# Performance work log

Measured on AMD Instinct MI355X. Metric: run time of the kernel, lower is better.

## Reference

```python
import numpy as np
import jax
import jax.numpy as jnp
from jax import lax

D_MODEL = 1024
BATCH = 32
SEQ = 2048
DEPTH = 4

N_MIXERS = 4
PLE_DIM = 256
D_FF = 4 * D_MODEL
NORM_EPS = 1e-6

A_HEADS = 8
A_DV = D_MODEL // A_HEADS
A_DQK = A_DV // 2
A_CHUNK = 128
A_SPLITS = (A_HEADS * A_DQK, A_HEADS * A_DQK, D_MODEL, D_MODEL, A_HEADS, A_HEADS)

B_HEADS = 8
B_DK = 128
B_DV = D_MODEL // B_HEADS
B_FDIM = B_HEADS * B_DK
B_CHUNK = 16
B_SPLITS = (B_FDIM, B_FDIM, D_MODEL, D_MODEL)

C_HALF = 2 * D_MODEL
C_GROUPS = 8
C_GROUP_W = C_HALF // C_GROUPS
C_CHUNK = 128

D_RNN = D_MODEL
D_BLOCK_W = 256
D_BLOCKS = D_RNN // D_BLOCK_W
D_CONV = 4
RG_C = 8.0


def _rmsnorm(x, gain):
    x32 = x.astype(jnp.float32)
    y = x32 * lax.rsqrt(jnp.mean(x32 * x32, axis=-1, keepdims=True) + NORM_EPS)
    return (y * gain.astype(jnp.float32)).astype(x.dtype)


def _split(z, sizes):
    idx = np.cumsum(sizes)[:-1].tolist()
    return jnp.split(z, idx, axis=-1)


def _to_chunks(t, size):
    b, s, h = t.shape[:3]
    t = t.reshape((b, s // size, size, h) + t.shape[3:])
    return jnp.transpose(t, (1, 0, 3, 2) + tuple(range(4, t.ndim)))


def _from_chunks(t):
    t = jnp.transpose(t, (1, 0, 3, 2) + tuple(range(4, t.ndim)))
    b, nc, size, h = t.shape[:4]
    return t.reshape((b, nc * size, h) + t.shape[4:])


def _mlstm_chunkwise(q, k, v, log_i, log_f):
    bsz, _, nh, dk = q.shape
    dv = v.shape[-1]
    L = A_CHUNK
    mask = jnp.tril(jnp.ones((L, L), dtype=bool))

    def step(carry, inp):
        c_st, n_st, m_st = carry
        qc, kc, vc, ic, fc = inp
        b = jnp.cumsum(fc, axis=-1)
        inter = b + m_st[..., None]
        dmat = jnp.where(mask, b[..., :, None] - b[..., None, :] + ic[..., None, :], -jnp.inf)
        m_t = jnp.maximum(inter, jnp.max(dmat, axis=-1))
        s = jnp.einsum('bhtd,bhsd->bhts', qc, kc) * jnp.exp(dmat - m_t[..., None])
        w_inter = jnp.exp(inter - m_t)
        num = jnp.einsum('bhts,bhsv->bhtv', s, vc) + w_inter[..., None] * jnp.einsum('bhtd,bhdv->bhtv', qc, c_st)
        den = jnp.sum(s, axis=-1) + w_inter * jnp.einsum('bhtd,bhd->bht', qc, n_st)
        out = num / jnp.maximum(jnp.abs(den), jnp.exp(-m_t))[..., None]
        b_last = b[..., -1]
        tail = b_last[..., None] - b + ic
        m_new = jnp.maximum(b_last + m_st, jnp.max(tail, axis=-1))
        decay = jnp.exp(b_last + m_st - m_new)
        wk = jnp.exp(tail - m_new[..., None])
        c_new = decay[..., None, None] * c_st + jnp.einsum('bhs,bhsd,bhsv->bhdv', wk, kc, vc)
        n_new = decay[..., None] * n_st + jnp.einsum('bhs,bhsd->bhd', wk, kc)
        return (c_new, n_new, m_new), out

    init = (jnp.zeros((bsz, nh, dk, dv), jnp.float32),
            jnp.zeros((bsz, nh, dk), jnp.float32),
            jnp.zeros((bsz, nh), jnp.float32))
    xs = (_to_chunks(q, L), _to_chunks(k, L), _to_chunks(v, L), _to_chunks(log_i, L), _to_chunks(log_f, L))
    _, out = lax.scan(step, init, xs)
    return _from_chunks(out)


def _mlstm_mixer(x, w_in, ig_bias, fg_bias, head_gain, w_out):
    bsz, s, _ = x.shape
    f32 = jnp.float32
    q, k, v, o, ig, fg = _split(x @ w_in, A_SPLITS)
    q = q.reshape(bsz, s, A_HEADS, A_DQK).astype(f32) * (A_DQK ** -0.5)
    k = k.reshape(bsz, s, A_HEADS, A_DQK).astype(f32)
    v = v.reshape(bsz, s, A_HEADS, A_DV).astype(f32)
    log_i = ig.astype(f32) + ig_bias.astype(f32)
    log_f = jax.nn.log_sigmoid(fg.astype(f32) + fg_bias.astype(f32))
    hcell = _rmsnorm(_mlstm_chunkwise(q, k, v, log_i, log_f), head_gain)
    y = jax.nn.sigmoid(o.astype(f32)) * hcell.reshape(bsz, s, D_MODEL)
    return y.astype(x.dtype) @ w_out


def _hgrn2_chunkwise(q, k, v, log_f):
    bsz, _, nh, dk = q.shape
    dv = v.shape[-1]
    L = B_CHUNK
    mask = jnp.tril(jnp.ones((L, L), dtype=bool))[:, :, None]

    def step(s_st, inp):
        qc, kc, vc, gc = inp
        g = jnp.cumsum(gc, axis=-2)
        decay = jnp.exp(jnp.where(mask, g[..., :, None, :] - g[..., None, :, :], -jnp.inf))
        attn = jnp.einsum('bhtc,bhsc,bhtsc->bhts', qc, kc, decay)
        out = jnp.einsum('bhts,bhsv->bhtv', attn, vc) + jnp.einsum('bhtc,bhcv->bhtv', qc * jnp.exp(g), s_st)
        g_last = g[..., -1:, :]
        s_new = (jnp.exp(g_last[..., 0, :])[..., None] * s_st
                 + jnp.einsum('bhsc,bhsv->bhcv', kc * jnp.exp(g_last - g), vc))
        return s_new, out

    init = jnp.zeros((bsz, nh, dk, dv), jnp.float32)
    xs = (_to_chunks(q, L), _to_chunks(k, L), _to_chunks(v, L), _to_chunks(log_f, L))
    _, out = lax.scan(step, init, xs)
    return _from_chunks(out)


def _hgrn2_mixer(x, w_in, lower_bound, head_gain, w_out):
    bsz, s, _ = x.shape
    f32 = jnp.float32
    q, fz, i_in, g = _split(x @ w_in, B_SPLITS)
    fz = fz.astype(f32)
    lb = lower_bound.astype(f32)
    log_f = jnp.logaddexp(jnp.log(lb), jnp.log1p(-lb) + jax.nn.log_sigmoid(fz))
    key = (1.0 - lb) * jax.nn.sigmoid(-fz)
    shp = (bsz, s, B_HEADS, B_DK)
    o = _hgrn2_chunkwise(q.astype(f32).reshape(shp), key.reshape(shp),
                         i_in.astype(f32).reshape(bsz, s, B_HEADS, B_DV), log_f.reshape(shp))
    o = _rmsnorm(o, head_gain).reshape(bsz, s, D_MODEL) * jax.nn.silu(g.astype(f32))
    return o.astype(x.dtype) @ w_out


def _gmlp_mixer(x, w_in, ln_gain, ln_bias, w_s, b_s, w_out):
    bsz, s, _ = x.shape
    f32 = jnp.float32
    u, v = jnp.split(jax.nn.gelu(x @ w_in), 2, axis=-1)
    v32 = v.astype(f32)
    mu = jnp.mean(v32, axis=-1, keepdims=True)
    var = jnp.mean(jnp.square(v32 - mu), axis=-1, keepdims=True)
    v32 = (v32 - mu) * lax.rsqrt(var + NORM_EPS) * ln_gain.astype(f32) + ln_bias.astype(f32)
    vc = v32.reshape(bsz, s // C_CHUNK, C_CHUNK, C_GROUPS, C_GROUP_W)
    w_causal = jnp.tril(w_s.astype(f32))
    vm = jnp.einsum('gts,bnsgc->bntgc', w_causal, vc) + b_s.astype(f32).T[:, :, None]
    y = u.astype(f32) * vm.reshape(bsz, s, C_HALF)
    return y.astype(x.dtype) @ w_out


def _linrec_combine(e1, e2):
    a1, b1 = e1
    a2, b2 = e2
    return a1 * a2, a2 * b1 + b2


def _rglru_mixer(x, w_in, conv_w, conv_b, w_a, b_a, w_x, b_x, lam, w_out):
    bsz, s, _ = x.shape
    f32 = jnp.float32
    gate_br, xb = jnp.split(x @ w_in, 2, axis=-1)
    xb = lax.conv_general_dilated(xb, conv_w[:, None, :], window_strides=(1,), padding=[(D_CONV - 1, 0)],
                                  dimension_numbers=('NWC', 'WIO', 'NWC'), feature_group_count=D_RNN) + conv_b
    xg = xb.astype(f32).reshape(bsz, s, D_BLOCKS, D_BLOCK_W)
    r = jax.nn.sigmoid(jnp.einsum('bsnc,ncd->bsnd', xg, w_a.astype(f32)).reshape(bsz, s, D_RNN) + b_a.astype(f32))
    ig = jax.nn.sigmoid(jnp.einsum('bsnc,ncd->bsnd', xg, w_x.astype(f32)).reshape(bsz, s, D_RNN) + b_x.astype(f32))
    log_a = -RG_C * r * jax.nn.softplus(-lam.astype(f32))
    a = jnp.exp(log_a)
    beta = jnp.sqrt(-jnp.expm1(2.0 * log_a)) * (ig * xg.reshape(bsz, s, D_RNN))
    _, hseq = lax.associative_scan(_linrec_combine, (a, beta), axis=1)
    y = hseq * jax.nn.gelu(gate_br.astype(f32))
    return y.astype(x.dtype) @ w_out


def _sqrelu_mlp(x, w_up, w_down):
    return jnp.square(jax.nn.relu(x @ w_up)) @ w_down


def setup_inputs(seed: int = 0) -> dict:
    key = jax.random.key(seed)
    keys = iter(jax.random.split(key, 48))

    def nrm(shape, scale):
        return scale * jax.random.normal(next(keys), shape, jnp.float32)

    def gain(shape):
        return 1.0 + nrm(shape, 0.05)

    n_a, n_b, n_c, n_d = [len(range(m, DEPTH, N_MIXERS)) for m in range(N_MIXERS)]
    d = D_MODEL
    u = jax.random.uniform(next(keys), (n_d, D_RNN), jnp.float32, 0.9, 0.999)
    a0 = u ** (1.0 / RG_C)
    return {
        'x': nrm((BATCH, SEQ, d), 1.0),
        'p': nrm((DEPTH, BATCH, SEQ, PLE_DIM), 1.0),
        'norm_gains': gain((DEPTH, 5, d)),
        'mlp_w_up': nrm((DEPTH, d, D_FF), d ** -0.5),
        'mlp_w_down': nrm((DEPTH, D_FF, d), D_FF ** -0.5),
        'ple_w_up': nrm((DEPTH, PLE_DIM, d), PLE_DIM ** -0.5),
        'ple_w_gate': nrm((DEPTH, d, d), d ** -0.5),
        'a_w_in': nrm((n_a, d, sum(A_SPLITS)), d ** -0.5),
        'a_ig_bias': nrm((n_a, A_HEADS), 0.1),
        'a_fg_bias': jnp.linspace(3.0, 6.0, A_HEADS, dtype=jnp.float32) + nrm((n_a, A_HEADS), 0.1),
        'a_head_gain': gain((n_a, A_HEADS, A_DV)),
        'a_w_out': nrm((n_a, A_HEADS * A_DV, d), (A_HEADS * A_DV) ** -0.5),
        'b_w_in': nrm((n_b, d, sum(B_SPLITS)), d ** -0.5),
        'b_lower_bound': 1.0 + nrm((DEPTH, B_FDIM), 0.1),
        'b_head_gain': gain((n_b, B_HEADS, B_DV)),
        'b_w_out': nrm((n_b, B_HEADS * B_DV, d), (B_HEADS * B_DV) ** -0.5),
        'c_w_in': nrm((n_c, d, 2 * C_HALF), d ** -0.5),
        'c_ln_gain': gain((n_c, C_HALF)),
        'c_ln_bias': nrm((n_c, C_HALF), 0.02),
        'c_spatial_w': nrm((n_c, C_GROUPS, C_CHUNK, C_CHUNK), C_CHUNK ** -0.5),
        'c_spatial_b': 1.0 + nrm((n_c, C_GROUPS, C_CHUNK), 0.02),
        'c_w_out': nrm((n_c, C_HALF, d), C_HALF ** -0.5),
        'd_w_in': nrm((n_d, d, 2 * D_RNN), d ** -0.5),
        'd_conv_w': nrm((n_d, D_CONV, D_RNN), D_CONV ** -0.5),
        'd_conv_b': nrm((n_d, D_RNN), 0.02),
        'd_w_a': nrm((n_d, D_BLOCKS, D_BLOCK_W, D_BLOCK_W), D_BLOCK_W ** -0.5),
        'd_b_a': nrm((n_d, D_RNN), 0.02),
        'd_w_x': nrm((n_d, D_BLOCKS, D_BLOCK_W, D_BLOCK_W), D_BLOCK_W ** -0.5),
        'd_b_x': nrm((n_d, D_RNN), 0.02),
        'd_lambda': jnp.log(a0) - jnp.log1p(-a0),
        'd_w_out': nrm((n_d, D_RNN, d), D_RNN ** -0.5),
    }


def reference(x, p, norm_gains, mlp_w_up, mlp_w_down, ple_w_up, ple_w_gate,
              a_w_in, a_ig_bias, a_fg_bias, a_head_gain, a_w_out,
              b_w_in, b_lower_bound, b_head_gain, b_w_out,
              c_w_in, c_ln_gain, c_ln_bias, c_spatial_w, c_spatial_b, c_w_out,
              d_w_in, d_conv_w, d_conv_b, d_w_a, d_b_a, d_w_x, d_b_x, d_lambda, d_w_out):
    lb = jnp.cumsum(jax.nn.softmax(b_lower_bound.astype(jnp.float32), axis=0), axis=0)
    lb = lb - lb[0]
    h = x
    for i in range(DEPTH):
        kind, j = i % N_MIXERS, i // N_MIXERS
        hn = _rmsnorm(h, norm_gains[i, 0])
        if kind == 0:
            y = _mlstm_mixer(hn, a_w_in[j], a_ig_bias[j], a_fg_bias[j], a_head_gain[j], a_w_out[j])
        elif kind == 1:
            y = _hgrn2_mixer(hn, b_w_in[j], lb[i], b_head_gain[j], b_w_out[j])
        elif kind == 2:
            y = _gmlp_mixer(hn, c_w_in[j], c_ln_gain[j], c_ln_bias[j], c_spatial_w[j], c_spatial_b[j], c_w_out[j])
        else:
            y = _rglru_mixer(hn, d_w_in[j], d_conv_w[j], d_conv_b[j], d_w_a[j], d_b_a[j],
                             d_w_x[j], d_b_x[j], d_lambda[j], d_w_out[j])
# ... rest of the reference not shown
```

## Files before the change

### kernel.hip

```cpp
#include <hip/hip_runtime.h>
#include <hip/hip_cooperative_groups.h>
#include <cstdio>
namespace cg = cooperative_groups;

#ifndef ONE_LAUNCH
#define ONE_LAUNCH 1
#endif

#define LAS __attribute__((address_space(3)))
typedef unsigned short bf16_t;
typedef short bf16x8 __attribute__((ext_vector_type(8)));
typedef short s16x4 __attribute__((ext_vector_type(4)));
typedef float f32x4 __attribute__((ext_vector_type(4)));
typedef float f32x2 __attribute__((ext_vector_type(2)));
typedef unsigned u32x4 __attribute__((ext_vector_type(4)));
typedef unsigned u32x2 __attribute__((ext_vector_type(2)));

constexpr int MTOK = 65536, DM = 1024, SEQL = 2048;
constexpr float EPS = 1e-6f;
constexpr int NTHREADS = 512;
constexpr int LDS_BYTES = 147456;

constexpr size_t W_UP = 4096ull * 1024, W_DN = 1024ull * 4096, W_G = 1024ull * 1024, W_PU = 1024ull * 256;
constexpr size_t LW = W_UP + W_DN + W_G + W_PU;
// ... 391 lines not shown
    else if (j == 21) { t.src = P->in[I_COUT]; t.lds = 1024; t.K = 2048; t.nvalid = 1024; npad = 1024; t.dst = W + OFF_C_OUT; }
    else if (j == 22) { t.src = P->in[I_DIN]; t.lds = 2048; t.K = 1024; t.nvalid = 2048; npad = 2048; t.dst = W + OFF_D_IN; }
    else if (j == 23) { t.src = P->in[I_DOUT]; t.lds = 1024; t.K = 1024; t.nvalid = 1024; npad = 1024; t.dst = W + OFF_D_OUT; }
    else { const int q = j - 24, blk = q >> 2, pn = (q >> 1) & 1, which = q & 1;
        t.src = (which ? P->in[I_DWX] : P->in[I_DWA]) + (size_t)blk * 65536 + pn * 128; t.lds = 256; t.K = 256; t.nvalid = 128; npad = 128;
        t.dst = W + OFF_D_G + (size_t)blk * 512 * 256 + (size_t)(pn * 256 + which * 128) * 256; }
    t.ldd = t.K; t.ntn = npad / 64; t.t0 = (t.K / 64) * t.ntn;
    return t;
}
constexpr int NTJOBS = 40;
__device__ __forceinline__ void prep_phase(KP P, LAS unsigned char* lds) {
    const int tid = opaque_tid();
    LAS int* tstart = (LAS int*)(lds + 32768);
    LAS float* tile = (LAS float*)lds;
    if (tid == 0) { int s = 0; for (int j = 0; j < NTJOBS; ++j) { tstart[j] = s; s += make_tjob(P, j).t0; } tstart[NTJOBS] = s; }
    __syncthreads();
    const int total = tstart[NTJOBS];
    for (int gt = blockIdx.x; gt < total; gt += gridDim.x) {
        int j = 0; while (tstart[j + 1] <= gt) ++j;
        const TJob t = make_tjob(P, j);
        const int lt = gt - tstart[j]; const int kt = lt / t.ntn, ntile = lt - kt * t.ntn; const int k0 = kt * 64, n0 = ntile * 64;
        { const int kk = tid >> 4, nn = (tid & 15) * 4;
#pragma unroll
            for (int i = 0; i < 2; ++i) { const int k = kk + 32 * i; f32x4 v = (f32x4){0.f, 0.f, 0.f, 0.f};
                if (n0 + nn < t.nvalid) v = *(const f32x4*)(t.src + (size_t)(k0 + k) * t.lds + n0 + nn);
                tile[k * 65 + nn] = v[0]; tile[k * 65 + nn + 1] = v[1]; tile[k * 65 + nn + 2] = v[2]; tile[k * 65 + nn + 3] = v[3]; } }
        __syncthreads();
        { const int n = tid >> 3, k8 = (tid & 7) * 8; float v[8];
#pragma unroll
            for (int e = 0; e < 8; ++e) v[e] = tile[(k8 + e) * 65 + n];
            u32x4 w; w.x = pk2(v[0], v[1]); w.y = pk2(v[2], v[3]); w.z = pk2(v[4], v[5]); w.w = pk2(v[6], v[7]);
            *(u32x4*)(t.dst + (size_t)(n0 + n) * t.ldd + k0 + k8) = w; }
        __syncthreads();
    }
    { bf16_t* Wsb = (bf16_t*)(P->ws + WS_W) + OFF_C_WS; const float* sw = P->in[I_CSW];
        for (int i = blockIdx.x * NTHREADS + tid; i < 8 * 128 * 128; i += gridDim.x * NTHREADS) { const int s = i & 127, t = (i >> 7) & 127; Wsb[i] = f2bf(s <= t ? sw[i] : 0.f); } }
    if (blockIdx.x == 0) { float* lb = (float*)(P->ws + WS_LB); const float* s = P->in[I_BLB];
        for (int c = tid; c < 1024; c += NTHREADS) { const float a0 = s[c], a1 = s[1024 + c], a2 = s[2048 + c], a3 = s[3072 + c]; const float mx = fmaxf(fmaxf(a0, a1), fmaxf(a2, a3));
            const float e0 = __expf(a0 - mx), e1 = __expf(a1 - mx), e2 = __expf(a2 - mx), e3 = __expf(a3 - mx); lb[c] = e1 * fast_rcp(e0 + e1 + e2 + e3);
            lb[1024 + c] = -8.0f * __logf(1.0f + __expf(-P->in[I_DLAM][c])); } }
    rowpass(P->in[I_X], nullptr, nullptr, nullptr, nullptr, nullptr, P->in[I_NG], (bf16_t*)(P->ws + WS_HN), 1, nullptr, nullptr, nullptr, nullptr, (float*)(P->ws + WS_LB + 512 * 1024));
}

__device__ __forceinline__ float incl_scan_sum(float v, int lane) {
#pragma unroll
    for (int d = 1; d < 64; d <<= 1) { const float t = __shfl_up(v, d); if (lane >= d) v += t; }
    return v;
}
__device__ __forceinline__ float incl_scan_max(float v, int lane) {
#pragma unroll
    for (int d = 1; d < 64; d <<= 1) { const float t = __shfl_up(v, d); if (lane >= d) v = fmaxf(v, t); }
    return v;
}
#define LDS_BARRIER() do { asm volatile("s_waitcnt lgkmcnt(0)" ::: "memory"); __builtin_amdgcn_s_barrier(); asm volatile("" ::: "memory"); } while (0)
__device__ __forceinline__ void mlstm_core(KP P, LAS unsigned char* lds) {
    const int tid = opaque_tid(), w = __builtin_amdgcn_readfirstlane(tid >> 6), lane = tid & 63, fr = lane & 15, fq = lane >> 4;
    const bf16_t* z = (const bf16_t*)(P->ws + WS_Z); const float* gate = (const float*)(P->ws + WS_GATE); bf16_t* yout = (bf16_t*)(P->ws + WS_YP);
    constexpr int PQ = 160, PV = 320, PP = 288, PC = 160;
    LAS unsigned char* Qs = lds; LAS unsigned char* Ks = lds + 20480; LAS unsigned char* Vs = lds + 40960; LAS unsigned char* Ps = lds + 81920; LAS unsigned char* Cb = lds + 118784;
    LAS float* fa = (LAS float*)(lds + 141824); LAS float* fM = fa + 128; LAS float* fb = fa + 256; LAS float* fwk = fa + 384;
    for (int unit = blockIdx.x; unit < 256; unit += gridDim.x) {
        const int b = unit >> 3, h = unit & 7;
        const float ib = P->in[I_AIB][h], fbias = P->in[I_AFB][h];
        __syncthreads();
        for (int i = tid; i < 144 * 80 / 2; i += NTHREADS) ((LAS unsigned*)Cb)[i] = 0u;
        if (tid < 128) { LAS unsigned* vp = (LAS unsigned*)(Vs + tid * PV + 256); unsigned zz, one; asm volatile("v_mov_b32 %0, 0" : "=v"(zz)); asm volatile("v_mov_b32 %0, 0x3f80" : "=v"(one)); vp[0] = one;
#pragma unroll
            for (int i = 1; i < 16; ++i) vp[i] = zz; }
        f32x4 st[5];
#pragma unroll
        for (int i = 0; i < 5; ++i) st[i] = (f32x4){0.f, 0.f, 0.f, 0.f};
        float m_state = 0.f;
        u32x4 nq[2], nk[2], nv[4]; float nig = 0.f, nfg = 0.f;
        { const size_t r0 = (size_t)b * SEQL;
#pragma unroll
            for (int i = 0; i < 2; ++i) { const int idx = tid + i * 512, row = idx >> 3, pc = idx & 7;
                nq[i] = *(const u32x4*)(z + (r0 + row) * 3072 + h * 64 + pc * 8); nk[i] = *(const u32x4*)(z + (r0 + row) * 3072 + 512 + h * 64 + pc * 8); }
#pragma unroll
            for (int i = 0; i < 4; ++i) { const int idx = tid + i * 512, row = idx >> 4, pc = idx & 15; nv[i] = *(const u32x4*)(z + (r0 + row) * 3072 + 1024 + h * 128 + pc * 8); }
            if (tid < 128) { nig = gate[(r0 + tid) * 16 + h]; nfg = gate[(r0 + tid) * 16 + 8 + h]; } }
        for (int chunk = 0; chunk < 16; ++chunk) {
            const size_t r0 = (size_t)b * SEQL + chunk * 128;
#pragma unroll
            for (int i = 0; i < 2; ++i) { const int idx = tid + i * 512, row = idx >> 3, pc = idx & 7;
                u32x4 q = nq[i];
                q.x = pk2(bflo(q.x) * 0.125f, bfhi(q.x) * 0.125f); q.y = pk2(bflo(q.y) * 0.125f, bfhi(q.y) * 0.125f); q.z = pk2(bflo(q.z) * 0.125f, bfhi(q.z) * 0.125f); q.w = pk2(bflo(q.w) * 0.125f, bfhi(q.w) * 0.125f);
                *(LAS u32x4*)(Qs + row * PQ + pc * 16) = q;
                *(LAS u32x4*)(Ks + row * PQ + pc * 16) = nk[i]; }
#pragma unroll
            for (int i = 0; i < 4; ++i) { const int idx = tid + i * 512, row = idx >> 4, pc = idx & 15;
                *(LAS u32x4*)(Vs + row * PV + pc * 16) = nv[i]; }
            if (tid < 128) { const float ig = nig, fg = nfg;
                const float xf = fg + fbias; const float lf = fminf(xf, 0.f) - __logf(1.0f + __expf(-fabsf(xf)));
                fa[tid] = ig + ib; fb[tid] = lf; }
            if (chunk + 1 < 16) { const size_t r1 = r0 + 128;
#pragma unroll
                for (int i = 0; i < 2; ++i) { const int idx = tid + i * 512, row = idx >> 3, pc = idx & 7;
                    nq[i] = *(const u32x4*)(z + (r1 + row) * 3072 + h * 64 + pc * 8); nk[i] = *(const u32x4*)(z + (r1 + row) * 3072 + 512 + h * 64 + pc * 8); }
#pragma unroll
                for (int i = 0; i < 4; ++i) { const int idx = tid + i * 512, row = idx >> 4, pc = idx & 15; nv[i] = *(const u32x4*)(z + (r1 + row) * 3072 + 1024 + h * 128 + pc * 8); }
                if (tid < 128) { nig = gate[(r1 + tid) * 16 + h]; nfg = gate[(r1 + tid) * 16 + 8 + h]; } }
            LDS_BARRIER();
            if (w == 0) {
                const float lf0 = fb[lane], lf1 = fb[64 + lane], li0 = fa[lane], li1 = fa[64 + lane];
                const float c0 = incl_scan_sum(lf0, lane); const float tot0 = __shfl(c0, 63); const float c1 = incl_scan_sum(lf1, lane) + tot0;
                const float a0 = li0 - c0, a1 = li1 - c1;
                const float p0 = incl_scan_max(a0, lane); const float pt = __shfl(p0, 63); const float p1 = fmaxf(incl_scan_max(a1, lane), pt);
                const float M0 = fmaxf(m_state, p0), M1 = fmaxf(m_state, p1);
                const float Ml = __shfl(M1, 63);
                fa[lane] = a0; fa[64 + lane] = a1; fM[lane] = M0; fM[64 + lane] = M1; fb[lane] = c0; fb[64 + lane] = c1;
                fwk[lane] = __expf(a0 - Ml); fwk[64 + lane] = __expf(a1 - Ml);
            }
            LDS_BARRIER();
            const float Mlast = fM[127], blast = fb[127];
            const int t = 16 * w + fr;
            const float Mt = fM[t], bt = fb[t];
            const float winter = __expf(m_state - Mt);
            u32x2 ogv[8];
#pragma unroll
            for (int n = 0; n < 8; ++n) ogv[n] = *(const u32x2*)(z + (r0 + t) * 3072 + 2048 + h * 128 + 16 * n + fq * 4);
            bf16x8 qf[2];
            qf[0] = ldk(Qs + t * PQ + fq * 16); qf[1] = ldk(Qs + t * PQ + 64 + fq * 16);
            for (int n = 0; n <= (w | 1); ++n) {
                f32x4 a = (f32x4){0.f, 0.f, 0.f, 0.f};
                if (n <= w) {
                    const bf16x8 k0 = ldk(Ks + (16 * n + fr) * PQ + fq * 16), k1 = ldk(Ks + (16 * n + fr) * PQ + 64 + fq * 16);
                    a = MFMA16(k0, qf[0], a); a = MFMA16(k1, qf[1], a);
                    const f32x4 as4 = *(const LAS f32x4*)(fa + 16 * n + fq * 4);
#pragma unroll
                    for (int j = 0; j < 4; ++j) { const int s = 16 * n + fq * 4 + j; a[j] = (s <= t) ? a[j] * __expf(as4[j] - Mt) : 0.f; }
                }
                u32x2 pw; pw.x = pk2(a[0], a[1]); pw.y = pk2(a[2], a[3]);
                *(LAS u32x2*)(Ps + t * PP + (16 * n + fq * 4) * 2) = pw;
            }
            asm volatile("s_waitcnt lgkmcnt(0)" ::: "memory");
            f32x4 o[9];
#pragma unroll
            for (int n = 0; n < 9; ++n) { f32x4 c = (f32x4){0.f, 0.f, 0.f, 0.f};
                c = MFMA16(ldk(Cb + (16 * n + fr) * PC + fq * 16), qf[0], c); c = MFMA16(ldk(Cb + (16 * n + fr) * PC + 64 + fq * 16), qf[1], c);
                o[n] = c * winter; }
            for (int ks = 0; ks <= (w >> 1); ++ks) {
                const bf16x8 pf = ldk(Ps + t * PP + ks * 64 + fq * 16);
#pragma unroll
                for (int n = 0; n < 9; ++n) o[n] = MFMA16(ldt(Vs + (ks * 32) * PV + (16 * n) * 2, PV, fr, fq), pf, o[n]);
            }
            {
                float den = __shfl(o[8][0], fr);
                const float dn = fast_rcp(fmaxf(fabsf(den), __expf(-(bt + Mt))));
                float ss = 0.f;
#pragma unroll
                for (int n = 0; n < 8; ++n) { o[n] = o[n] * dn; ss += o[n][0] * o[n][0] + o[n][1] * o[n][1] + o[n][2] * o[n][2] + o[n][3] * o[n][3]; }
                ss += __shfl_xor(ss, 16); ss += __shfl_xor(ss, 32);
                const float rs = __builtin_amdgcn_rsqf(ss * (1.0f / 128.0f) + EPS);
                const float* hg = P->in[I_AHG] + h * 128;
#pragma unroll
                for (int n = 0; n < 8; ++n) { const int v0 = 16 * n + fq * 4;
                    const u32x2 og = ogv[n];
                    const f32x4 g4 = *(const f32x4*)(hg + v0);
                    const float y0 = o[n][0] * rs * g4[0] * sigmoidf_(bflo(og.x)), y1 = o[n][1] * rs * g4[1] * sigmoidf_(bfhi(og.x));
                    const float y2 = o[n][2] * rs * g4[2] * sigmoidf_(bflo(og.y)), y3 = o[n][3] * rs * g4[3] * sigmoidf_(bfhi(og.y));
                    u32x2 yw; yw.x = pk2(y0, y1); yw.y = pk2(y2, y3);
                    *(u32x2*)(yout + (r0 + t) * 1024 + h * 128 + v0) = yw; }
            }
            {
                const float decay = __expf(m_state - Mlast);
#pragma unroll
                for (int i = 0; i < 5; ++i) st[i] = st[i] * decay;
                for (int ks = 0; ks < 4; ++ks) {
                    const f32x4 wa = *(const LAS f32x4*)(fwk + ks * 32 + fq * 8), wb = *(const LAS f32x4*)(fwk + ks * 32 + fq * 8 + 4);
                    const bf16x8 vf = ldt(Vs + (ks * 32) * PV + (16 * w) * 2, PV, fr, fq);
                    bf16x8 kf[4];
#pragma unroll
                    for (int dt = 0; dt < 4; ++dt) { const u32x4 kr = as_u32x4(ldt(Ks + (ks * 32) * PQ + (16 * dt) * 2, PQ, fr, fq)); u32x4 ksc;
                        ksc.x = pk2(bflo(kr.x) * wa[0], bfhi(kr.x) * wa[1]); ksc.y = pk2(bflo(kr.y) * wa[2], bfhi(kr.y) * wa[3]);
                        ksc.z = pk2(bflo(kr.z) * wb[0], bfhi(kr.z) * wb[1]); ksc.w = pk2(bflo(kr.w) * wb[2], bfhi(kr.w) * wb[3]);
                        kf[dt] = as_bf16x8(ksc); st[dt] = MFMA16(kf[dt], vf, st[dt]); }
                    if (w < 4) { const bf16x8 v8 = ldt(Vs + (ks * 32) * PV + 128 * 2, PV, fr, fq);
                        const bf16x8 kw = (w == 0) ? kf[0] : (w == 1) ? kf[1] : (w == 2) ? kf[2] : kf[3];
                        st[4] = MFMA16(kw, v8, st[4]); }
                }
            }
            m_state = blast + Mlast;
            LDS_BARRIER();
#pragma unroll
            for (int dt = 0; dt < 4; ++dt) { u32x2 cw; cw.x = pk2(st[dt][0], st[dt][1]); cw.y = pk2(st[dt][2], st[dt][3]);
                *(LAS u32x2*)(Cb + (16 * w + fr) * PC + (16 * dt + fq * 4) * 2) = cw; }
            if (w < 4) { u32x2 cw; cw.x = pk2(st[4][0], st[4][1]); cw.y = pk2(st[4][2], st[4][3]);
                *(LAS u32x2*)(Cb + (128 + fr) * PC + (16 * w + fq * 4) * 2) = cw; }
        }
    }
    __syncthreads();
}

__device__ __forceinline__ void hgrn_core(KP P, LAS unsigned char* lds) {
    const int tid = opaque_tid(), w = __builtin_amdgcn_readfirstlane(tid >> 6), lane = tid & 63, fr = lane & 15, fq = lane >> 4;
    const bf16_t* z = (const bf16_t*)(P->ws + WS_Z); const float* lbv = (const float*)(P->ws + WS_LB); bf16_t* yout = (bf16_t*)(P->ws + WS_YP);
    constexpr int PT = 288, PA = 96;
    LAS unsigned char* Qt = lds; LAS unsigned char* Qh = lds + 9216; LAS unsigned char* Kh = lds + 18432; LAS unsigned char* Vs = lds + 27648; LAS unsigned char* At = lds + 36864;
    LAS unsigned char* Sb = lds + 40960;
    LAS float* gl = (LAS float*)(lds + 77824);
    LAS float* seg = (LAS float*)(lds + 78336);
    LAS float* ssp = (LAS float*)(lds + 80384);
    const int c = tid & 127, tq = tid >> 7;
    for (int unit = blockIdx.x; unit < 256; unit += gridDim.x) {
        const int b = unit >> 3, h = unit & 7;
        const float lb = lbv[h * 128 + c];
        __syncthreads();
        for (int i = tid; i < 128 * 144 / 2; i += NTHREADS) ((LAS unsigned*)Sb)[i] = 0u;
        f32x4 S[8];
#pragma unroll
        for (int i = 0; i < 8; ++i) S[i] = (f32x4){0.f, 0.f, 0.f, 0.f};
        bf16_t nq[8], nf[8]; u32x4 nv; u32x2 ng2[2];
        { const size_t r0 = (size_t)b * SEQL;
#pragma unroll
            for (int i = 0; i < 8; ++i) { const size_t ro = (r0 + tq * 8 + i) * 4096 + h * 128 + c; nq[i] = z[ro]; nf[i] = z[ro + 1024]; }
            nv = *(const u32x4*)(z + (r0 + (tid >> 4)) * 4096 + 2048 + h * 128 + (tid & 15) * 8);
#pragma unroll
            for (int tt = 0; tt < 2; ++tt) ng2[tt] = *(const u32x2*)(z + (r0 + 16 * tt + fr) * 4096 + 3072 + h * 128 + 16 * w + fq * 4); }
        for (int chunk = 0; chunk < 64; ++chunk) {
            const size_t r0 = (size_t)b * SEQL + chunk * 32;
            float qv[8], kv[8], cs[8];
            const u32x2 cg0 = ng2[0], cg1 = ng2[1];
            { float run = 0.f;
#pragma unroll
                for (int i = 0; i < 8; ++i) {
                    qv[i] = bf2f(nq[i]); const float fz = bf2f(nf[i]);
                    const float f = lb + (1.0f - lb) * sigmoidf_(fz); kv[i] = 1.0f - f; run += __logf(f); cs[i] = run; }
                seg[tq * 128 + c] = run; }
            { const int row = tid >> 4, pc = tid & 15;
                *(LAS u32x4*)(Vs + row * PT + pc * 16) = nv; }
            if (chunk + 1 < 64) { const size_t r1 = r0 + 32;
#pragma unroll
                for (int i = 0; i < 8; ++i) { const size_t ro = (r1 + tq * 8 + i) * 4096 + h * 128 + c; nq[i] = z[ro]; nf[i] = z[ro + 1024]; }
                nv = *(const u32x4*)(z + (r1 + (tid >> 4)) * 4096 + 2048 + h * 128 + (tid & 15) * 8);
#pragma unroll
                for (int tt = 0; tt < 2; ++tt) ng2[tt] = *(const u32x2*)(z + (r1 + 16 * tt + fr) * 4096 + 3072 + h * 128 + 16 * w + fq * 4); }
            LDS_BARRIER();
            { const float s0 = seg[c], s1 = seg[128 + c], s2 = seg[256 + c], s3 = seg[384 + c];
                const float pre = (tq > 0 ? s0 : 0.f) + (tq > 1 ? s1 : 0.f) + (tq > 2 ? s2 : 0.f); const float glast = (s0 + s1) + (s2 + s3);
#pragma unroll
                for (int i = 0; i < 8; ++i) { const float g = pre + cs[i]; const int t = tq * 8 + i;
                    const float eg = __expf(g), er = __expf(g - glast);
                    *(LAS bf16_t*)(Qh + t * PT + c * 2) = f2bf(qv[i] * eg);
                    *(LAS bf16_t*)(Qt + t * PT + c * 2) = f2bf(qv[i] * er);
                    *(LAS bf16_t*)(Kh + t * PT + c * 2) = f2bf(kv[i] * fast_rcp(er)); }
                if (tq == 0) gl[c] = __expf(glast); }
            LDS_BARRIER();
            f32x4 o[2];
#pragma unroll
            for (int tt = 0; tt < 2; ++tt) { f32x4 a = (f32x4){0.f, 0.f, 0.f, 0.f};
#pragma unroll
                for (int ks = 0; ks < 4; ++ks) a = MFMA16(ldk(Sb + (16 * w + fr) * PT + ks * 64 + fq * 16), ldk(Qh + (16 * tt + fr) * PT + ks * 64 + fq * 16), a);
                o[tt] = a; }
            if (w < 4) { const int tt = w >> 1, stl = w & 1; f32x4 a = (f32x4){0.f, 0.f, 0.f, 0.f};
                if (!(tt == 0 && stl == 1)) {
#pragma unroll
                    for (int ks = 0; ks < 4; ++ks) a = MFMA16(ldk(Kh + (16 * stl + fr) * PT + ks * 64 + fq * 16), ldk(Qt + (16 * tt + fr) * PT + ks * 64 + fq * 16), a);
                    const int t = 16 * tt + fr;
#pragma unroll
                    for (int j = 0; j < 4; ++j) { const int s = 16 * stl + fq * 4 + j; if (s > t) a[j] = 0.f; }
                }
                u32x2 aw; aw.x = pk2(a[0], a[1]); aw.y = pk2(a[2], a[3]);
                *(LAS u32x2*)(At + (16 * tt + fr) * PA + (16 * stl + fq * 4) * 2) = aw; }
            LDS_BARRIER();
            { const bf16x8 vf = ldt(Vs + (16 * w) * 2, PT, fr, fq);
#pragma unroll
                for (int tt = 0; tt < 2; ++tt) { o[tt] = MFMA16(vf, ldk(At + (16 * tt + fr) * PA + fq * 16), o[tt]);
                    float ss = o[tt][0] * o[tt][0] + o[tt][1] * o[tt][1] + o[tt][2] * o[tt][2] + o[tt][3] * o[tt][3];
                    ss += __shfl_xor(ss, 16); ss += __shfl_xor(ss, 32);
                    if (fq == 0) ssp[(16 * tt + fr) * 8 + w] = ss; }
                const bf16x8 kf = ldt(Kh + (16 * w) * 2, PT, fr, fq);
                const f32x4 dc = *(const LAS f32x4*)(gl + 16 * w + fq * 4);
#pragma unroll
                for (int vt = 0; vt < 8; ++vt) { S[vt] = S[vt] * dc; S[vt] = MFMA16(kf, ldt(Vs + (16 * vt) * 2, PT, fr, fq), S[vt]); } }
            LDS_BARRIER();
#pragma unroll
            for (int vt = 0; vt < 8; ++vt) { u32x2 sw; sw.x = pk2(S[vt][0], S[vt][1]); sw.y = pk2(S[vt][2], S[vt][3]);
                *(LAS u32x2*)(Sb + (16 * vt + fr) * PT + (16 * w + fq * 4) * 2) = sw; }
            { const float* hg = P->in[I_BHG] + h * 128; const int v0 = 16 * w + fq * 4; const f32x4 g4 = *(const f32x4*)(hg + v0);
#pragma unroll
                for (int tt = 0; tt < 2; ++tt) { const int t = 16 * tt + fr;
                    const f32x4 sa = *(const LAS f32x4*)(ssp + t * 8), sb = *(const LAS f32x4*)(ssp + t * 8 + 4);
                    const float tot = ((sa[0] + sa[1]) + (sa[2] + sa[3])) + ((sb[0] + sb[1]) + (sb[2] + sb[3]));
                    const float rs = __builtin_amdgcn_rsqf(tot * (1.0f / 128.0f) + EPS);
                    const u32x2 gg = tt ? cg1 : cg0;
                    const float g0 = bflo(gg.x), g1 = bfhi(gg.x), g2 = bflo(gg.y), g3 = bfhi(gg.y);
                    const float y0 = o[tt][0] * rs * g4[0] * g0 * sigmoidf_(g0), y1 = o[tt][1] * rs * g4[1] * g1 * sigmoidf_(g1);
                    const float y2 = o[tt][2] * rs * g4[2] * g2 * sigmoidf_(g2), y3 = o[tt][3] * rs * g4[3] * g3 * sigmoidf_(g3);
                    u32x2 yw; yw.x = pk2(y0, y1); yw.y = pk2(y2, y3);
                    *(u32x2*)(yout + (r0 + t) * 1024 + h * 128 + v0) = yw; } }
        }
    }
    __syncthreads();
}

__device__ __forceinline__ void spatial_core(KP P, LAS unsigned char* lds) {
    const int tid = opaque_tid(), w = __builtin_amdgcn_readfirstlane(tid >> 6), lane = tid & 63, fr = lane & 15, fq = lane >> 4;
    bf16_t* z = (bf16_t*)(P->ws + WS_Z); const bf16_t* Wsb = (const bf16_t*)(P->ws + WS_W) + OFF_C_WS;
    constexpr int PVh = 544, PW = 288;
    LAS unsigned char* Vh = lds; LAS unsigned char* Wg = lds + 69632; LAS float* mu = (LAS float*)(lds + 106496); LAS float* rsd = mu + 128;
    for (int unit = blockIdx.x; unit < 512; unit += gridDim.x) {
        const size_t r0 = (size_t)unit * 128;
        __syncthreads();
        for (int rr = 0; rr < 16; ++rr) { const int row = 16 * w + rr; const bf16_t* vp = z + (r0 + row) * 4096 + 2048;
            float x[32]; float s = 0.f;
#pragma unroll
            for (int q = 0; q < 4; ++q) { const u32x4 v = *(const u32x4*)(vp + (q * 64 + lane) * 8);
                x[q * 8 + 0] = bflo(v.x); x[q * 8 + 1] = bfhi(v.x); x[q * 8 + 2] = bflo(v.y); x[q * 8 + 3] = bfhi(v.y); x[q * 8 + 4] = bflo(v.z); x[q * 8 + 5] = bfhi(v.z); x[q * 8 + 6] = bflo(v.w); x[q * 8 + 7] = bfhi(v.w); }
#pragma unroll
            for (int e = 0; e < 32; ++e) s += x[e];
            s = wave_sum(s); const float mean = s * (1.0f / 2048.0f); float qd = 0.f;
#pragma unroll
            for (int e = 0; e < 32; ++e) { const float d = x[e] - mean; qd += d * d; }
            qd = wave_sum(qd);
            if (lane == 0) { mu[row] = mean; rsd[row] = __builtin_amdgcn_rsqf(qd * (1.0f / 2048.0f) + EPS); } }
        __syncthreads();
        for (int g = 0; g < 8; ++g) {
            { const int pc = tid & 31; float gn[8], bi[8];
#pragma unroll
                for (int e = 0; e < 8; ++e) { gn[e] = P->in[I_CLG][g * 256 + pc * 8 + e]; bi[e] = P->in[I_CLB][g * 256 + pc * 8 + e]; }
#pragma unroll
                for (int i = 0; i < 8; ++i) { const int row = (tid >> 5) + i * 16;
                    const u32x4 v = *(const u32x4*)(z + (r0 + row) * 4096 + 2048 + g * 256 + pc * 8); const float m = mu[row], r = rsd[row];
                    u32x4 o; o.x = pk2((bflo(v.x) - m) * r * gn[0] + bi[0], (bfhi(v.x) - m) * r * gn[1] + bi[1]); o.y = pk2((bflo(v.y) - m) * r * gn[2] + bi[2], (bfhi(v.y) - m) * r * gn[3] + bi[3]);
                    o.z = pk2((bflo(v.z) - m) * r * gn[4] + bi[4], (bfhi(v.z) - m) * r * gn[5] + bi[5]); o.w = pk2((bflo(v.w) - m) * r * gn[6] + bi[6], (bfhi(v.w) - m) * r * gn[7] + bi[7]);
                    *(LAS u32x4*)(Vh + row * PVh + pc * 16) = o; }
#pragma unroll
                for (int i = 0; i < 4; ++i) { const int idx = tid + i * 512, row = idx >> 4, p2 = idx & 15;
                    *(LAS u32x4*)(Wg + row * PW + p2 * 16) = *(const u32x4*)(Wsb + (size_t)g * 16384 + row * 128 + p2 * 8); } }
            __syncthreads();
            bf16x8 bf[2][4];
#pragma unroll
            for (int ci = 0; ci < 2; ++ci)
#pragma unroll
                for (int ks = 0; ks < 4; ++ks) bf[ci][ks] = ldt(Vh + (ks * 32) * PVh + (16 * (2 * w + ci)) * 2, PVh, fr, fq);
#pragma unroll
            for (int tt = 0; tt < 8; ++tt) { f32x4 a0 = (f32x4){0.f, 0.f, 0.f, 0.f}, a1 = a0;
#pragma unroll
                for (int ks = 0; ks < 4; ++ks) if (ks <= (tt >> 1)) { const bf16x8 af = ldk(Wg + (16 * tt + fr) * PW + ks * 64 + fq * 16); a0 = MFMA16(bf[0][ks], af, a0); a1 = MFMA16(bf[1][ks], af, a1); }
                const int t = 16 * tt + fr; const float bs = P->in[I_CSB][g * 128 + t];
                bf16_t* up = z + (r0 + t) * 4096 + g * 256 + 32 * w + fq * 4;
                { const u32x2 uu = *(const u32x2*)up; u32x2 yw; yw.x = pk2(bflo(uu.x) * (a0[0] + bs), bfhi(uu.x) * (a0[1] + bs)); yw.y = pk2(bflo(uu.y) * (a0[2] + bs), bfhi(uu.y) * (a0[3] + bs)); *(u32x2*)up = yw; }
                { const u32x2 uu = *(const u32x2*)(up + 16); u32x2 yw; yw.x = pk2(bflo(uu.x) * (a1[0] + bs), bfhi(uu.x) * (a1[1] + bs)); yw.y = pk2(bflo(uu.y) * (a1[2] + bs), bfhi(uu.y) * (a1[3] + bs)); *(u32x2*)(up + 16) = yw; } }
            __syncthreads();
        }
    }
    __syncthreads();
}

__device__ __forceinline__ void conv_pass(KP P) {
    const bf16_t* z = (const bf16_t*)(P->ws + WS_Z); bf16_t* xc = (bf16_t*)(P->ws + WS_YP);
    const int gtid = blockIdx.x * NTHREADS + opaque_tid(), nth = gridDim.x * NTHREADS;
    const int oct = gtid & 127;
    float cw[4][8], cb[8];
#pragma unroll
    for (int e = 0; e < 8; ++e) { cb[e] = P->in[I_DCB][oct * 8 + e];
#pragma unroll
        for (int j = 0; j < 4; ++j) cw[j][e] = P->in[I_DCW][j * 1024 + oct * 8 + e]; }
    for (int idx = gtid; idx < (MTOK / 8) * 128; idx += nth) {
        const int r0 = (idx >> 7) * 8; const bool first = (r0 & (SEQL - 1)) == 0;
        u32x4 xr[11];
#pragma unroll
        for (int i = 0; i < 11; ++i) { xr[i] = (u32x4){0u, 0u, 0u, 0u}; if (i >= 3 || !first) xr[i] = *(const u32x4*)(z + (size_t)(r0 - 3 + i) * 2048 + 1024 + oct * 8); }
#pragma unroll
        for (int o = 0; o < 8; ++o) { float a[8];
#pragma unroll
            for (int e = 0; e < 8; ++e) a[e] = cb[e];
#pragma unroll
            for (int j = 0; j < 4; ++j) { const u32x4 v = xr[o + j];
                a[0] += cw[j][0] * bflo(v.x); a[1] += cw[j][1] * bfhi(v.x); a[2] += cw[j][2] * bflo(v.y); a[3] += cw[j][3] * bfhi(v.y);
                a[4] += cw[j][4] * bflo(v.z); a[5] += cw[j][5] * bfhi(v.z); a[6] += cw[j][6] * bflo(v.w); a[7] += cw[j][7] * bfhi(v.w); }
            u32x4 ow; ow.x = pk2(a[0], a[1]); ow.y = pk2(a[2], a[3]); ow.z = pk2(a[4], a[5]); ow.w = pk2(a[6], a[7]);
            *(u32x4*)(xc + (size_t)(r0 + o) * 1024 + oct * 8) = ow; }
    }
}
__device__ __forceinline__ void scan_pass(KP P, LAS unsigned char* lds) {
    const bf16_t* z = (const bf16_t*)(P->ws + WS_Z); const bf16_t* loga = z + (size_t)MTOK * 2048; const bf16_t* beta = loga + (size_t)MTOK * 1024; bf16_t* y = (bf16_t*)(P->ws + WS_YP);
    LAS float* sA = (LAS float*)lds; LAS float* sB = sA + 512 * 8;
    const int tid = opaque_tid(), seg = tid >> 4, o = tid & 15;
    for (int unit = blockIdx.x; unit < 256; unit += gridDim.x) {
        const int b = unit >> 3; const int ch0 = ((unit & 7) * 16 + o) * 8; const size_t row0 = (size_t)b * SEQL + seg * 64;
        float SL[8], B[8];
#pragma unroll
        for (int e = 0; e < 8; ++e) { SL[e] = 0.f; B[e] = 0.f; }
#pragma unroll 4
        for (int t = 0; t < 64; ++t) { const u32x4 lv = *(const u32x4*)(loga + (row0 + t) * 1024 + ch0), bv = *(const u32x4*)(beta + (row0 + t) * 1024 + ch0);
            const float l[8] = {bflo(lv.x), bfhi(lv.x), bflo(lv.y), bfhi(lv.y), bflo(lv.z), bfhi(lv.z), bflo(lv.w), bfhi(lv.w)};
            const float be[8] = {bflo(bv.x), bfhi(bv.x), bflo(bv.y), bfhi(bv.y), bflo(bv.z), bfhi(bv.z), bflo(bv.w), bfhi(bv.w)};
#pragma unroll
            for (int e = 0; e < 8; ++e) { B[e] = __expf(l[e]) * B[e] + be[e]; SL[e] += l[e]; } }
        __syncthreads();
#pragma unroll
        for (int e = 0; e < 8; ++e) { sA[tid * 8 + e] = __expf(SL[e]); sB[tid * 8 + e] = B[e]; }
        __syncthreads();
        float H[8];
#pragma unroll
        for (int e = 0; e < 8; ++e) H[e] = 0.f;
        for (int s = 0; s < seg; ++s) {
#pragma unroll
            for (int e = 0; e < 8; ++e) H[e] = sA[(s * 16 + o) * 8 + e] * H[e] + sB[(s * 16 + o) * 8 + e]; }
        for (int t0 = 0; t0 < 64; t0 += 4) { u32x4 lvv[4], bvv[4], gvv[4];
#pragma unroll
            for (int i = 0; i < 4; ++i) { lvv[i] = *(const u32x4*)(loga + (row0 + t0 + i) * 1024 + ch0); bvv[i] = *(const u32x4*)(beta + (row0 + t0 + i) * 1024 + ch0); gvv[i] = *(const u32x4*)(z + (row0 + t0 + i) * 2048 + ch0); }
#pragma unroll
            for (int i = 0; i < 4; ++i) { const u32x4 lv = lvv[i], bv = bvv[i], gv = gvv[i];
                const float l[8] = {bflo(lv.x), bfhi(lv.x), bflo(lv.y), bfhi(lv.y), bflo(lv.z), bfhi(lv.z), bflo(lv.w), bfhi(lv.w)};
                const float be[8] = {bflo(bv.x), bfhi(bv.x), bflo(bv.y), bfhi(bv.y), bflo(bv.z), bfhi(bv.z), bflo(bv.w), bfhi(bv.w)};
                const float gg[8] = {bflo(gv.x), bfhi(gv.x), bflo(gv.y), bfhi(gv.y), bflo(gv.z), bfhi(gv.z), bflo(gv.w), bfhi(gv.w)};
                float yv[8];
#pragma unroll
                for (int e = 0; e < 8; ++e) { H[e] = __expf(l[e]) * H[e] + be[e]; yv[e] = H[e] * gelu_tanh(gg[e]); }
                u32x4 ow; ow.x = pk2(yv[0], yv[1]); ow.y = pk2(yv[2], yv[3]); ow.z = pk2(yv[4], yv[5]); ow.w = pk2(yv[6], yv[7]);
                *(u32x4*)(y + (row0 + t0 + i) * 1024 + ch0) = ow; } }
    }
    __syncthreads();
}

constexpr int NPHASES = 39;
enum { T_PREP, T_GEMM, T_GEMMRG, T_ROW, T_MLSTM, T_HGRN, T_SPATIAL, T_CONV, T_SCAN };
__device__ __forceinline__ void decode(int ph, int& type, int& layer, int& sub) {
    if (ph == 0) { type = T_PREP; layer = 0; sub = 0; return; }
    int base, cbase;
    if (ph < 10) { layer = 0; base = 1; cbase = 4; } else if (ph < 19) { layer = 1; base = 10; cbase = 13; } else if (ph < 28) { layer = 2; base = 19; cbase = 22; } else { layer = 3; base = 28; cbase = 33; }
    if (ph >= cbase) { const int k = ph - cbase;
        if (k == 0) { type = T_ROW; sub = 1; } else if (k == 1) { type = T_GEMM; sub = 2; } else if (k == 2) { type = T_GEMM; sub = 3; } else if (k == 3) { type = T_ROW; sub = 2; } else if (k == 4) { type = T_GEMM; sub = 4; } else { type = T_ROW; sub = 3; }
        return; }
    const int k = ph - base;
    if (layer < 3) { if (k == 0) { type = T_GEMM; sub = 0; } else if (k == 1) { type = layer == 0 ? T_MLSTM : layer == 1 ? T_HGRN : T_SPATIAL; sub = 0; } else { type = T_GEMM; sub = 1; } }
    else { if (k == 0) { type = T_GEMM; sub = 0; } else if (k == 1) { type = T_CONV; sub = 0; } else if (k == 2) { type = T_GEMMRG; sub = 0; } else if (k == 3) { type = T_SCAN; sub = 0; } else { type = T_GEMM; sub = 1; } }
}

__global__ void __launch_bounds__(NTHREADS, 2) fwd_kernel(Params Pk) {
    extern __shared__ __attribute__((aligned(16))) unsigned char smem[];
    LAS unsigned char* lds = (LAS unsigned char*)smem;
    const int ph_lo = Pk.ph_lo, ph_hi = Pk.ph_hi;
    if (ph_lo < 0) cg::this_grid().sync();
    volatile LAS unsigned* bst = (volatile LAS unsigned*)(lds + (LDS_BYTES - 16));
    if (threadIdx.x == 0) { bst[0] = 0u; bst[1] = 0u; }
    __syncthreads();
    const XcdBarrier gbar = xcd_barrier_post((unsigned*)(Pk.ws + WS_BAR), bst);
    for (int ph = ph_lo; ph < ph_hi; ++ph) {
        KP P = (KP)__builtin_amdgcn_kernarg_segment_ptr();
        asm volatile("" : "+s"(P));
        unsigned char* ws = P->ws;
        bf16_t* W = (bf16_t*)(ws + WS_W); bf16_t* HN = (bf16_t*)(ws + WS_HN); bf16_t* Z = (bf16_t*)(ws + WS_Z); bf16_t* YP = (bf16_t*)(ws + WS_YP); bf16_t* PB = (bf16_t*)(ws + WS_PB);
        int type, layer, sub; decode(ph, type, layer, sub);
        if (type == T_PREP) prep_phase(P, lds);
        else if (type == T_GEMM) {
            const int njobs = (sub == 2) ? 2 : 1;
            for (int j = 0; j < njobs; ++j) {
                pg8::Gemm g; EpiGen e; e.gate = nullptr; e.gate_pn = -1; e.act = 0; g.M = MTOK;
                bf16_t* L = W + (size_t)layer * LW;
                if (sub == 0) { g.A = HN; g.lda = 1024; g.K = 1024; g.ldb = 1024; e.O = Z;
                    if (layer == 0) { g.Bt = W + OFF_A_IN; g.N = 3328; e.ldc = 3072; e.gate = (float*)(ws + WS_GATE); e.gate_pn = 12; }
                    else if (layer == 1) { g.Bt = W + OFF_B_IN; g.N = 4096; e.ldc = 4096; }
                    else if (layer == 2) { g.Bt = W + OFF_C_IN; g.N = 4096; e.ldc = 4096; e.act = 1; }
                    else { g.Bt = W + OFF_D_IN; g.N = 2048; e.ldc = 2048; } }
                else if (sub == 1) { g.N = 1024; e.O = (bf16_t*)P->out; e.ldc = 1024;
                    if (layer == 2) { g.A = Z; g.lda = 4096; g.K = 2048; g.ldb = 2048; g.Bt = W + OFF_C_OUT; }
                    else { g.A = YP; g.lda = 1024; g.K = 1024; g.ldb = 1024; g.Bt = W + (layer == 0 ? OFF_A_OUT : layer == 1 ? OFF_B_OUT : OFF_D_OUT); } }
                else if (sub == 2) {
                    if (j == 0) { g.A = HN; g.lda = 1024; g.K = 1024; g.ldb = 1024; g.Bt = L; g.N = 4096; e.O = Z; e.ldc = 4096; e.act = 2; }
                    else { g.A = PB; g.lda = 256; g.K = 256; g.ldb = 256; g.Bt = L + W_UP + W_DN + W_G; g.N = 1024; e.O = YP; e.ldc = 1024; } }
                else if (sub == 3) { g.A = Z; g.lda = 4096; g.K = 4096; g.ldb = 4096; g.Bt = L + W_UP; g.N = 1024; e.O = (bf16_t*)P->out; e.ldc = 1024; }
                else { g.A = HN; g.lda = 1024; g.K = 1024; g.ldb = 1024; g.Bt = L + W_UP + W_DN; g.N = 1024; e.O = YP; e.ldc = 1024; e.act = 3; }
                pg8::StaticOrder S; S.init(g.M, g.N, (int)gridDim.x, (int)blockIdx.x);
                pg8::gemm_phase<EpiGen>(lds, g, S, e);
            }
        }
        else if (type == T_GEMMRG) {
            for (int blk = 0; blk < 4; ++blk) {
                pg8::Gemm g; g.M = MTOK; g.N = 512; g.K = 256; g.A = YP + blk * 256; g.lda = 1024; g.Bt = W + OFF_D_G + (size_t)blk * 512 * 256; g.ldb = 256;
                EpiRg e; e.xc = YP; e.loga = Z + (size_t)MTOK * 2048; e.beta = e.loga + (size_t)MTOK * 1024; e.b_a = P->in[I_DBA]; e.b_x = P->in[I_DBX]; e.spt = (const float*)(ws + WS_LB) + 1024; e.blk = blk;
                pg8::StaticOrder S; S.init(g.M, g.N, (int)gridDim.x, (int)blockIdx.x);
                pg8::gemm_phase<EpiRg>(lds, g, S, e);
            }
        }
        else if (type == T_ROW) {
            const float* ng = P->in[I_NG] + (size_t)layer * 5 * 1024;
            bf16_t* HBuf = (bf16_t*)P->out;
            float* RS = (float*)(ws + WS_LB + 512 * 1024);
            if (sub == 1) rowpass(layer == 0 ? P->in[I_X] : nullptr, HN, HBuf, ng + 1024, nullptr, nullptr, ng + 2048, HN, 1, P->in[I_P] + (size_t)layer * MTOK * 256, PB, layer == 0 ? nullptr : RS, ng, RS);
            else if (sub == 2) rowpass(nullptr, HN, HBuf, ng + 3072, nullptr, nullptr, nullptr, HN, 0, nullptr, nullptr, RS, ng + 2048, nullptr);
            else if (layer < 3) rowpass(nullptr, HN, YP, ng + 4096, nullptr, nullptr, ng + 5120, HN, 1, nullptr, nullptr, nullptr, nullptr, RS);
            else rowpass(nullptr, HN, YP, ng + 4096, P->out, nullptr, nullptr, nullptr, 0, nullptr, nullptr);
        }
        else if (type == T_MLSTM) mlstm_core(P, lds);
        else if (type == T_HGRN) hgrn_core(P, lds);
        else if (type == T_SPATIAL) spatial_core(P, lds);
        else if (type == T_CONV) conv_pass(P);
        else if (type == T_SCAN) scan_pass(P, lds);
        if (ph + 1 < ph_hi) xcd_barrier(gbar);
    }
}

extern "C" void kernel_launch(void* const* d_in, const int* in_sizes, int n_in, void* d_out, int out_size, void* d_ws, size_t ws_size, hipStream_t stream) {
    static int grid = 0;
    if (grid == 0) {
        if (n_in != 31 || in_sizes[0] != MTOK * DM || out_size != MTOK * DM || ws_size < WS_END) { fprintf(stderr, "kernel_launch: unexpected shapes (n_in %d, ws %zu)\n", n_in, ws_size); grid = -1; return; }
        int dev = 0, cus = 0, per_cu = 0;
        hipGetDevice(&dev); hipDeviceGetAttribute(&cus, hipDeviceAttributeMultiprocessorCount, dev);
        hipFuncSetAttribute((const void*)fwd_kernel, hipFuncAttributeMaxDynamicSharedMemorySize, LDS_BYTES);
        hipOccupancyMaxActiveBlocksPerMultiprocessor(&per_cu, (const void*)fwd_kernel, NTHREADS, LDS_BYTES);
        if (per_cu < 1) per_cu = 1;
        grid = cus * per_cu;
        (void)hipGetLastError();
    }
    if (grid < 0) return;
    Params p{};
    for (int i = 0; i < 31; ++i) p.in[i] = (const float*)d_in[i];
    p.out = (float*)d_out; p.ws = (unsigned char*)d_ws;
    (void)hipMemsetAsync((unsigned char*)d_ws + WS_BAR, 0, XCD_BAR_WORDS * sizeof(unsigned), stream);
#if ONE_LAUNCH
    p.ph_lo = 0; p.ph_hi = NPHASES;
    void* args[] = {&p};
    hipError_t e = hipLaunchCooperativeKernel((const void*)fwd_kernel, dim3(grid), dim3(NTHREADS), args, LDS_BYTES, stream);
    if (e != hipSuccess) fprintf(stderr, "cooperative launch failed: %s (grid %d)\n", hipGetErrorString(e), grid);
#else
    for (int ph = 0; ph < NPHASES; ++ph) { p.ph_lo = ph; p.ph_hi = ph + 1; hipLaunchKernelGGL(fwd_kernel, dim3(grid), dim3(NTHREADS), LDS_BYTES, stream, p); }
#endif
}
```

Before: 9.802 ms.

## Software-pipeline global loads in gMLP spatial gating core

The stats pass now batches four rows of loads per wave before reducing, which raises memory-level parallelism. In the per-group loop, the next group's V-half and W_s tiles are prefetched into registers while the current group computes, and the U-half values and biases are loaded before the MFMA loop. __syncthreads calls are replaced with LDS-only barriers. This hides global load latency behind compute at the cost of more register pressure, which could reduce occupancy or cause spills.

```diff
diff --git a/kernel.hip b/kernel.hip
--- a/kernel.hip
+++ b/kernel.hip
@@ -717,33 +717,48 @@
     for (int unit = blockIdx.x; unit < 512; unit += gridDim.x) {
         const size_t r0 = (size_t)unit * 128;
         __syncthreads();
-        for (int rr = 0; rr < 16; ++rr) { const int row = 16 * w + rr; const bf16_t* vp = z + (r0 + row) * 4096 + 2048;
-            float x[32]; float s = 0.f;
-#pragma unroll
-            for (int q = 0; q < 4; ++q) { const u32x4 v = *(const u32x4*)(vp + (q * 64 + lane) * 8);
-                x[q * 8 + 0] = bflo(v.x); x[q * 8 + 1] = bfhi(v.x); x[q * 8 + 2] = bflo(v.y); x[q * 8 + 3] = bfhi(v.y); x[q * 8 + 4] = bflo(v.z); x[q * 8 + 5] = bfhi(v.z); x[q * 8 + 6] = bflo(v.w); x[q * 8 + 7] = bfhi(v.w); }
-#pragma unroll
-            for (int e = 0; e < 32; ++e) s += x[e];
-            s = wave_sum(s); const float mean = s * (1.0f / 2048.0f); float qd = 0.f;
-#pragma unroll
-            for (int e = 0; e < 32; ++e) { const float d = x[e] - mean; qd += d * d; }
-            qd = wave_sum(qd);
-            if (lane == 0) { mu[row] = mean; rsd[row] = __builtin_amdgcn_rsqf(qd * (1.0f / 2048.0f) + EPS); } }
+        for (int rb = 0; rb < 4; ++rb) { u32x4 xr[4][4];
+#pragma unroll
+            for (int j = 0; j < 4; ++j)
+#pragma unroll
+                for (int q = 0; q < 4; ++q) xr[j][q] = *(const u32x4*)(z + (r0 + 16 * w + rb * 4 + j) * 4096 + 2048 + (q * 64 + lane) * 8);
+#pragma unroll
+            for (int j = 0; j < 4; ++j) { const int row = 16 * w + rb * 4 + j; float x[32]; float s = 0.f;
+#pragma unroll
+                for (int q = 0; q < 4; ++q) { const u32x4 v = xr[j][q];
+                    x[q * 8 + 0] = bflo(v.x); x[q * 8 + 1] = bfhi(v.x); x[q * 8 + 2] = bflo(v.y); x[q * 8 + 3] = bfhi(v.y); x[q * 8 + 4] = bflo(v.z); x[q * 8 + 5] = bfhi(v.z); x[q * 8 + 6] = bflo(v.w); x[q * 8 + 7] = bfhi(v.w); }
+#pragma unroll
+                for (int e = 0; e < 32; ++e) s += x[e];
+                s = wave_sum(s); const float mean = s * (1.0f / 2048.0f); float qd = 0.f;
+#pragma unroll
+                for (int e = 0; e < 32; ++e) { const float d = x[e] - mean; qd += d * d; }
+                qd = wave_sum(qd);
+                if (lane == 0) { mu[row] = mean; rsd[row] = __builtin_amdgcn_rsqf(qd * (1.0f / 2048.0f) + EPS); } } }
         __syncthreads();
+        const int pc = tid & 31;
+        u32x4 pvr[8], pwr[4];
+#define SP_LOADG(gg) do { _Pragma("unroll") for (int i = 0; i < 8; ++i) pvr[i] = *(const u32x4*)(z + (r0 + (tid >> 5) + i * 16) * 4096 + 2048 + (gg) * 256 + pc * 8); \
+            _Pragma("unroll") for (int i = 0; i < 4; ++i) { const int idx = tid + i * 512; pwr[i] = *(const u32x4*)(Wsb + (size_t)(gg) * 16384 + (idx >> 4) * 128 + (idx & 15) * 8); } } while (0)
+        SP_LOADG(0);
         for (int g = 0; g < 8; ++g) {
-            { const int pc = tid & 31; float gn[8], bi[8];
+            { float gn[8], bi[8];
 #pragma unroll
                 for (int e = 0; e < 8; ++e) { gn[e] = P->in[I_CLG][g * 256 + pc * 8 + e]; bi[e] = P->in[I_CLB][g * 256 + pc * 8 + e]; }
 #pragma unroll
                 for (int i = 0; i < 8; ++i) { const int row = (tid >> 5) + i * 16;
-                    const u32x4 v = *(const u32x4*)(z + (r0 + row) * 4096 + 2048 + g * 256 + pc * 8); const float m = mu[row], r = rsd[row];
+                    const u32x4 v = pvr[i]; const float m = mu[row], r = rsd[row];
                     u32x4 o; o.x = pk2((bflo(v.x) - m) * r * gn[0] + bi[0], (bfhi(v.x) - m) * r * gn[1] + bi[1]); o.y = pk2((bflo(v.y) - m) * r * gn[2] + bi[2], (bfhi(v.y) - m) * r * gn[3] + bi[3]);
                     o.z = pk2((bflo(v.z) - m) * r * gn[4] + bi[4], (bfhi(v.z) - m) * r * gn[5] + bi[5]); o.w = pk2((bflo(v.w) - m) * r * gn[6] + bi[6], (bfhi(v.w) - m) * r * gn[7] + bi[7]);
                     *(LAS u32x4*)(Vh + row * PVh + pc * 16) = o; }
 #pragma unroll
                 for (int i = 0; i < 4; ++i) { const int idx = tid + i * 512, row = idx >> 4, p2 = idx & 15;
-                    *(LAS u32x4*)(Wg + row * PW + p2 * 16) = *(const u32x4*)(Wsb + (size_t)g * 16384 + row * 128 + p2 * 8); } }
-            __syncthreads();
+                    *(LAS u32x4*)(Wg + row * PW + p2 * 16) = pwr[i]; } }
+            u32x2 upre[8][2]; float bsv[8];
+#pragma unroll
+            for (int tt = 0; tt < 8; ++tt) { const int t = 16 * tt + fr; const bf16_t* up = z + (r0 + t) * 4096 + g * 256 + 32 * w + fq * 4;
+                upre[tt][0] = *(const u32x2*)up; upre[tt][1] = *(const u32x2*)(up + 16); bsv[tt] = P->in[I_CSB][g * 128 + t]; }
+            if (g + 1 < 8) SP_LOADG(g + 1);
+            LDS_BARRIER();
             bf16x8 bf[2][4];
 #pragma unroll
             for (int ci = 0; ci < 2; ++ci)
@@ -753,12 +768,13 @@
             for (int tt = 0; tt < 8; ++tt) { f32x4 a0 = (f32x4){0.f, 0.f, 0.f, 0.f}, a1 = a0;
 #pragma unroll
                 for (int ks = 0; ks < 4; ++ks) if (ks <= (tt >> 1)) { const bf16x8 af = ldk(Wg + (16 * tt + fr) * PW + ks * 64 + fq * 16); a0 = MFMA16(bf[0][ks], af, a0); a1 = MFMA16(bf[1][ks], af, a1); }
-                const int t = 16 * tt + fr; const float bs = P->in[I_CSB][g * 128 + t];
+                const int t = 16 * tt + fr; const float bs = bsv[tt];
                 bf16_t* up = z + (r0 + t) * 4096 + g * 256 + 32 * w + fq * 4;
-                { const u32x2 uu = *(const u32x2*)up; u32x2 yw; yw.x = pk2(bflo(uu.x) * (a0[0] + bs), bfhi(uu.x) * (a0[1] + bs)); yw.y = pk2(bflo(uu.y) * (a0[2] + bs), bfhi(uu.y) * (a0[3] + bs)); *(u32x2*)up = yw; }
-                { const u32x2 uu = *(const u32x2*)(up + 16); u32x2 yw; yw.x = pk2(bflo(uu.x) * (a1[0] + bs), bfhi(uu.x) * (a1[1] + bs)); yw.y = pk2(bflo(uu.y) * (a1[2] + bs), bfhi(uu.y) * (a1[3] + bs)); *(u32x2*)(up + 16) = yw; } }
-            __syncthreads();
+                { const u32x2 uu = upre[tt][0]; u32x2 yw; yw.x = pk2(bflo(uu.x) * (a0[0] + bs), bfhi(uu.x) * (a0[1] + bs)); yw.y = pk2(bflo(uu.y) * (a0[2] + bs), bfhi(uu.y) * (a0[3] + bs)); *(u32x2*)up = yw; }
+                { const u32x2 uu = upre[tt][1]; u32x2 yw; yw.x = pk2(bflo(uu.x) * (a1[0] + bs), bfhi(uu.x) * (a1[1] + bs)); yw.y = pk2(bflo(uu.y) * (a1[2] + bs), bfhi(uu.y) * (a1[3] + bs)); *(u32x2*)(up + 16) = yw; } }
+            LDS_BARRIER();
         }
+#undef SP_LOADG
     }
     __syncthreads();
 }
```

Result: no change. 9.765 ms (-0.4%).
